# Performance work log

Measured on AMD Instinct MI355X. Metric: run time of the kernel, lower is better.

Reference implementation:

```python
import math
import jax, jax.numpy as jnp
from jax import lax

D_MODEL = 1024
BATCH = 32
SEQ = 2048
DEPTH = 1
DEC_BATCH = 128
DEC_SEQ = 1
PAST_LEN = 8192

N_HEADS_A = 8
HEAD_DIM_A = 64
D_ATTN = N_HEADS_A * HEAD_DIM_A
DILATED_PATTERNS = ((128, 1), (512, 4), (2048, 16))
MAX_WINDOW = 2048
NUM_BUCKETS = 32
MAX_DISTANCE = 2048
N_HEADS_B = 16
HEAD_DIM_B = 64
D_INNER = N_HEADS_B * HEAD_DIM_B
N_SSM_GROUPS = 2
HEADS_PER_GROUP = N_HEADS_B // N_SSM_GROUPS
D_STATE = 128
CONV_WIDTH = 4
SSD_CHUNK = 128
D_XBC = D_INNER + 2 * N_SSM_GROUPS * D_STATE
D_MIX = D_ATTN + D_INNER
D_IN_PROJ = 3 * D_ATTN + D_INNER + D_XBC + N_HEADS_B
N_MEM = 256
N_HEADS_X = 4
HEAD_DIM_X = D_MODEL // N_HEADS_X
D_FF = ((8 * D_MODEL // 3 + 127) // 128) * 128
EPS = 1e-6
NEG_INF = -1e30


def rms_norm(x, g):
    x32 = x.astype(jnp.float32)
    y = x32 * lax.rsqrt(jnp.mean(x32 * x32, axis=-1, keepdims=True) + EPS)
    return (y * g.astype(jnp.float32)).astype(x.dtype)


def swiglu(x, w_gate, w_up, w_down):
    return (jax.nn.silu(x @ w_gate) * (x @ w_up)) @ w_down


def t5_bucket(dist):
    max_exact = NUM_BUCKETS // 2
    d = jnp.maximum(dist, 0)
    df = jnp.maximum(d, 1).astype(jnp.float32)
    large = max_exact + (jnp.log(df / max_exact) / math.log(MAX_DISTANCE / max_exact)
                         * (NUM_BUCKETS - max_exact)).astype(jnp.int32)
    large = jnp.minimum(large, NUM_BUCKETS - 1)
    return jnp.where(d < max_exact, d, large)


def dilated_attn_prompt(q, k, v, rel_bias, window, dilation):
    b, s, h, dh = q.shape
    n_back = window // dilation
    blk = n_back
    ls = s // dilation
    nb = -(-ls // blk)
    lp = nb * blk
    n = b * dilation

    def by_residue(a):
        a = a.reshape(b, ls, dilation, h, dh).transpose(0, 2, 1, 3, 4).reshape(n, ls, h, dh)
        a = jnp.pad(a, ((0, 0), (0, lp - ls), (0, 0), (0, 0)))
        return a.reshape(n, nb, blk, h, dh)

    def with_prev_block(a):
        prev = jnp.concatenate([jnp.zeros_like(a[:, :1]), a[:, :-1]], axis=1)
        return jnp.concatenate([prev, a], axis=2)

    qb = by_residue(q)
    kb = with_prev_block(by_residue(k))
    vb = with_prev_block(by_residue(v))
    qi = jnp.arange(blk)[:, None]
    kj = jnp.arange(2 * blk)[None, :]
    delta = qi + blk - kj
    band = (delta >= 0) & (delta <= n_back)
    exists = (jnp.arange(nb)[:, None, None] > 0) | (kj[None] >= blk)
    mask = band[None] & exists
    bias = jnp.transpose(rel_bias[t5_bucket(delta * dilation)], (2, 0, 1)).astype(jnp.float32)
    scores = jnp.einsum('nbqhd,nbkhd->nbhqk', qb, kb).astype(jnp.float32) * (HEAD_DIM_A ** -0.5)
    scores = jnp.where(mask[None, :, None], scores + bias[None, None], NEG_INF)
    lse = jax.nn.logsumexp(scores, axis=-1)
    p = jnp.exp(scores - lse[..., None])
    o = jnp.einsum('nbhqk,nbkhd->nbqhd', p, vb.astype(jnp.float32))
    o = o.reshape(n, lp, h, dh)[:, :ls]
    lse = jnp.transpose(lse, (0, 1, 3, 2)).reshape(n, lp, h)[:, :ls]
    o = o.reshape(b, dilation, ls, h, dh).transpose(0, 2, 1, 3, 4).reshape(b, s, h, dh)
    lse = lse.reshape(b, dilation, ls, h).transpose(0, 2, 1, 3).reshape(b, s, h)
    return o, lse


def dilated_attn_sample(q, k_all, v_all, rel_bias, window, dilation):
    t = q.shape[1]
    w = k_all.shape[1] - t
    offs = jnp.arange(window // dilation + 1) * dilation
    idx = w + jnp.arange(t)[:, None] - offs[None, :]
    valid = idx >= 0
    idx = jnp.maximum(idx, 0)
    kg = k_all[:, idx]
    vg = v_all[:, idx]
    bias = jnp.transpose(rel_bias[t5_bucket(offs)], (1, 0)).astype(jnp.float32)
    scores = jnp.einsum('bthd,btkhd->bhtk', q, kg).astype(jnp.float32) * (HEAD_DIM_A ** -0.5)
    scores = jnp.where(valid[None, None], scores + bias[None, :, None, :], NEG_INF)
    lse = jax.nn.logsumexp(scores, axis=-1)
    p = jnp.exp(scores - lse[..., None])
    o = jnp.einsum('bhtk,btkhd->bthd', p, vg.astype(jnp.float32))
    return o, jnp.transpose(lse, (0, 2, 1))


def denominator_mixture(outs, lses):
    wts = jax.nn.softmax(jnp.stack(lses, 0), axis=0)
    return jnp.einsum('pblh,pblhd->blhd', wts, jnp.stack(outs, 0))


def ssd_chunked(xs, dt, a, bm, cm, h0):
    b, L, G, E, P = xs.shape
    N = bm.shape[-1]
    Q = min(SSD_CHUNK, L)
    lp = -(-L // Q) * Q
    pad = lp - L
    xs = xs.astype(jnp.float32)
    bm = bm.astype(jnp.float32)
    cm = cm.astype(jnp.float32)
    if pad:
        xs = jnp.pad(xs, ((0, 0), (0, pad), (0, 0), (0, 0), (0, 0)))
        dt = jnp.pad(dt, ((0, 0), (0, pad), (0, 0), (0, 0)))
        bm = jnp.pad(bm, ((0, 0), (0, pad), (0, 0), (0, 0)))
        cm = jnp.pad(cm, ((0, 0), (0, pad), (0, 0), (0, 0)))
    nc = lp // Q
    xdt = (xs * dt[..., None]).reshape(b, nc, Q, G, E, P)
    la = (dt * a[None, None]).reshape(b, nc, Q, G, E).transpose(0, 1, 3, 4, 2)
    a_cs = jnp.cumsum(la, axis=-1)
    bc = bm.reshape(b, nc, Q, G, N)
    cc = cm.reshape(b, nc, Q, G, N)
    causal = jnp.tril(jnp.ones((Q, Q), dtype=bool))
    seg = a_cs[..., :, None] - a_cs[..., None, :]
    lmat = jnp.exp(jnp.where(causal, seg, -jnp.inf))
    cb = jnp.einsum('bclgn,bcsgn->bcgls', cc, bc)
    y_diag = jnp.einsum('bcgls,bcgels,bcsgep->bclgep', cb, lmat, xdt)
    decay_s = jnp.exp(a_cs[..., -1:] - a_cs)
    st = jnp.einsum('bcsgn,bcges,bcsgep->bcgepn', bc, decay_s, xdt)
    chunk_decay = jnp.exp(a_cs[..., -1])

    def step(h, inp):
        st_c, dec_c = inp
        return dec_c[..., None, None] * h + st_c, h

    h_last, h_in = lax.scan(step, h0, (jnp.transpose(st, (1, 0, 2, 3, 4, 5)),
                                       jnp.transpose(chunk_decay, (1, 0, 2, 3))))
    h_in = jnp.transpose(h_in, (1, 0, 2, 3, 4, 5))
    y_off = jnp.einsum('bclgn,bcgepn,bcgel->bclgep', cc, h_in, jnp.exp(a_cs))
    y = (y_diag + y_off).reshape(b, lp, G, E, P)[:, :L]
    return y, h_last


def mamba2_mixer(z, xbc_raw, dt_raw, conv_prev, ssm_prev, conv_w, conv_b, dt_bias, a_log, d_skip, g_ssm):
    b, l, _ = z.shape
    xin = jnp.concatenate([conv_prev.astype(jnp.float32), xbc_raw.astype(jnp.float32)], axis=1)
    new_conv = xin[:, -(CONV_WIDTH - 1):].astype(xbc_raw.dtype)
    xbc = lax.conv_general_dilated(xin, conv_w.astype(jnp.float32)[:, None, :], window_strides=(1,),
                                   padding='VALID', dimension_numbers=('NWC', 'WIO', 'NWC'),
                                   feature_group_count=D_XBC)
    xbc = jax.nn.silu(xbc + conv_b.astype(jnp.float32))
    xs = xbc[..., :D_INNER].reshape(b, l, N_SSM_GROUPS, HEADS_PER_GROUP, HEAD_DIM_B)
    bm = xbc[..., D_INNER:D_INNER + N_SSM_GROUPS * D_STATE].reshape(b, l, N_SSM_GROUPS, D_STATE)
    cm = xbc[..., D_INNER + N_SSM_GROUPS * D_STATE:].reshape(b, l, N_SSM_GROUPS, D_STATE)
    dt = jax.nn.softplus(dt_raw.astype(jnp.float32) + dt_bias.astype(jnp.float32))
    dt = dt.reshape(b, l, N_SSM_GROUPS, HEADS_PER_GROUP)
    a = -jnp.exp(a_log.astype(jnp.float32)).reshape(N_SSM_GROUPS, HEADS_PER_GROUP)
    h0 = ssm_prev.astype(jnp.float32).reshape(b, N_SSM_GROUPS, HEADS_PER_GROUP, HEAD_DIM_B, D_STATE)
    y, h_last = ssd_chunked(xs, dt, a, bm, cm, h0)
    y = y + d_skip.astype(jnp.float32).reshape(N_SSM_GROUPS, HEADS_PER_GROUP)[..., None] * xs
    gate = jax.nn.silu(z.astype(jnp.float32)).reshape(b, l, N_SSM_GROUPS, D_INNER // N_SSM_GROUPS)
    yg = y.reshape(b, l, N_SSM_GROUPS, D_INNER // N_SSM_GROUPS) * gate
    yg = yg * lax.rsqrt(jnp.mean(yg * yg, axis=-1, keepdims=True) + EPS)
    y = yg.reshape(b, l, D_INNER) * g_ssm.astype(jnp.float32)
    return y, new_conv, h_last.reshape(b, N_HEADS_B, HEAD_DIM_B, D_STATE)


def memory_kv(mem, g_mem, w_ck, w_cv):
    b = mem.shape[0]
    m = rms_norm(mem, g_mem)
    mk = (m @ w_ck).reshape(b, N_MEM, N_HEADS_X, HEAD_DIM_X)
    mv = (m @ w_cv).reshape(b, N_MEM, N_HEADS_X, HEAD_DIM_X)
    return mk, mv


def memory_attend(h, mk, mv, w_cq, w_co):
    b, l, _ = h.shape
    q = (h @ w_cq).reshape(b, l, N_HEADS_X, HEAD_DIM_X)
    s = jnp.einsum('blhd,bmhd->bhlm', q, mk).astype(jnp.float32) * (HEAD_DIM_X ** -0.5)
    p = jax.nn.softmax(s, axis=-1)
    o = jnp.einsum('bhlm,bmhd->blhd', p, mv.astype(jnp.float32))
    return o.reshape(b, l, N_HEADS_X * HEAD_DIM_X).astype(h.dtype) @ w_co


def decoder_layer(x, k_prev, v_prev, conv_prev, ssm_prev, mem_k, mem_v, rel_bias,
                  g_ffn1, w1_gate, w1_up, w1_down, g_mix, w_in, conv_w, conv_b, dt_bias, a_log,
                  d_skip, g_ssm, w_out, g_cross, w_cq, w_co, g_ffn2, w2_gate, w2_up, w2_down):
    b, l, _ = x.shape
    x = x + (0.5 * swiglu(rms_norm(x, g_ffn1), w1_gate, w1_up, w1_down)).astype(x.dtype)
    h = rms_norm(x, g_mix)
    proj = h @ w_in
    cuts = [D_ATTN, 2 * D_ATTN, 3 * D_ATTN, 3 * D_ATTN + D_INNER, 3 * D_ATTN + D_INNER + D_XBC]
    q, k, v, z, xbc_raw, dt_raw = jnp.split(proj, cuts, axis=-1)
    q = q.reshape(b, l, N_HEADS_A, HEAD_DIM_A)
    k = k.reshape(b, l, N_HEADS_A, HEAD_DIM_A)
    v = v.reshape(b, l, N_HEADS_A, HEAD_DIM_A)
    if k_prev is None:
        res = [dilated_attn_prompt(q, k, v, rel_bias, wnd, dil) for (wnd, dil) in DILATED_PATTERNS]
        keep = min(MAX_WINDOW, l)
        new_k, new_v = k[:, l - keep:], v[:, l - keep:]
        conv_prev = jnp.zeros((b, CONV_WIDTH - 1, D_XBC), xbc_raw.dtype)
        ssm_prev = jnp.zeros((b, N_HEADS_B, HEAD_DIM_B, D_STATE), jnp.float32)
    else:
        k_all = jnp.concatenate([k_prev.astype(k.dtype), k], axis=1)
        v_all = jnp.concatenate([v_prev.astype(v.dtype), v], axis=1)
        res = [dilated_attn_sample(q, k_all, v_all, rel_bias, wnd, dil) for (wnd, dil) in DILATED_PATTERNS]
        new_k, new_v = k, v
    o_attn = denominator_mixture([r[0] for r in res], [r[1] for r in res]).reshape(b, l, D_ATTN)
    y_ssm, new_conv, new_ssm = mamba2_mixer(z, xbc_raw, dt_raw, conv_prev, ssm_prev, conv_w, conv_b,
# ... rest of the reference not shown
```

## Files before the change

kernel.hip:

```cpp
#include <hip/hip_runtime.h>
#include <cstdio>
#include <cstdint>
namespace pg8 {
#define PG8_LAS __attribute__((address_space(3)))
typedef unsigned short bf16_t;
typedef short bf16x8 __attribute__((ext_vector_type(8)));
typedef float f32x4 __attribute__((ext_vector_type(4)));
typedef unsigned u32x4 __attribute__((ext_vector_type(4)));
constexpr int BM = 256, BK = 64, HALF = 128, HTB = HALF * BK * 2  , STAGE_BYTES = 8 * HTB, NXCD = 8, WGM = 8;

__host__ __device__ __forceinline__ int lds_byte(int r, int c) { const int st = (r >> 4) * 2 + (c >> 5), rr = r & 15, cc = c & 31, ob = rr * 64 + cc * 2; return st * 1024 + (ob ^ (((ob >> 9) & 1) << 5)); }
__host__ __device__ __forceinline__ void stage_rc(int b, int& R, int& C) { const int st = b / 1024, sb = b % 1024, swz = sb ^ (((sb >> 9) & 1) << 5); R = (st >> 1) * 16 + swz / 64; C = (st & 1) * 32 + (swz % 64) / 2; }
__host__ __device__ __forceinline__ int perm32(int rho) { const int n = rho >> 4, i = rho & 15; return 8 * (i >> 2) + 4 * n + (i & 3); }

struct Unit { int pm, pn, koff, ks; };
struct Gemm { const bf16_t* A; const bf16_t* Bt; int M, N, K, lda, ldb; };

struct StaticOrder {
    int nM, nN, nwg, G, c;
    __host__ __device__ void init(int M, int N, int G_, int c_) { nM = M / BM; nN = N / BM; nwg = nM * nN; G = G_; c = c_; }
    __host__ __device__ bool next(int i, Unit& u) const {
        const long L = (long)i * G + c; if (L >= nwg) return false;
        int wgid = (int)L; { const int q = nwg / NXCD, r = nwg % NXCD, xcd = wgid % NXCD, off = wgid / NXCD; wgid = (xcd < r ? xcd * (q + 1) : r * (q + 1) + (xcd - r) * q) + off; }
        const int nig = WGM * nN, gid = wgid / nig, fm = gid * WGM, gsz = (nM - fm) < WGM ? (nM - fm) : WGM;
// ... 468 lines not shown
        unsigned nloc = b.st[0], nx = b.st[1];
        if (nloc == 0u) { xcd_barrier_complete(bar, b.x, nloc, nx); b.st[0] = nloc; b.st[1] = nx; }
        const unsigned old = xb_add(&bar[XB_XSUB(b.x)], 1u);
        const unsigned gen = old / nloc;
        if (old + 1u == (gen + 1u) * nloc) {
            __builtin_amdgcn_fence(__ATOMIC_RELEASE, "agent");
            asm volatile("s_waitcnt vmcnt(0)" ::: "memory");
            const unsigned og = xb_add(&bar[XB_TOP], 1u);
            const unsigned tg = og / nx;
            if (og + 1u == (tg + 1u) * nx) xb_add(&bar[XB_TOPGEN], 1u);
            else XB_SPIN(xb_ld(&bar[XB_TOPGEN]) == tg, bar);
            __builtin_amdgcn_fence(__ATOMIC_ACQUIRE, "agent");
            xb_add(&bar[XB_XGEN(b.x)], 1u);
            asm volatile("s_waitcnt vmcnt(0)" ::: "memory");
        } else {
            XB_SPIN(xb_ld(&bar[XB_XGEN(b.x)]) == gen, bar);
            __builtin_amdgcn_fence(__ATOMIC_ACQUIRE, "agent");
            asm volatile("s_waitcnt vmcnt(0)" ::: "memory");
        }
    }
    __syncthreads();
}

struct Args { const float* in[34]; float* out; unsigned char* ws; int ph_lo, ph_hi, li, pad; };
struct Frame {
    LAS unsigned char* lds; volatile LAS unsigned* MISC; gu32* ctl;
    int tid, lane, wave, vcu, G;
    float* out; unsigned char* ws;
};
#define WSP(T, off) ((T*)(F.ws + (off)))
__device__ __forceinline__ void refresh(Frame& F) { int l; asm volatile("v_mbcnt_lo_u32_b32 %0, -1, 0\n\tv_mbcnt_hi_u32_b32 %0, -1, %0" : "=v"(l)); F.lane = l; F.tid = F.wave * 64 + l; }

__device__ __forceinline__ void tr_item(const float* W, int ldsrc, int ncols, int k0, int n0, bf16* WT, int K, int drow0, const float* gain, int gofs, LAS float* scr, int lane) {
    const int c = lane & 7, rk = lane >> 3;
    const int nn = n0 + 4 * c; const bool okc = nn < ncols; const int nc = okc ? nn : 0;
    f32x4 v[8];
#pragma unroll
    for (int ib = 0; ib < 8; ++ib) v[ib] = *(const GAS f32x4*)(W + (size_t)(k0 + 8 * ib + rk) * ldsrc + nc);
    const int kg = k0 + 8 * c - gofs; const bool useg = gain != nullptr && kg >= 0;
    const float* gp = gain ? gain + max(kg, 0) : W; const f32x4 ga = *(const GAS f32x4*)gp, gb = *(const GAS f32x4*)(gp + 4);
#pragma unroll
    for (int ib = 0; ib < 8; ++ib) { LAS float* d = scr + (8 * ib + rk) * 33 + 4 * c; const f32x4 x = okc ? v[ib] : (f32x4){0.f, 0.f, 0.f, 0.f}; d[0] = x.x; d[1] = x.y; d[2] = x.z; d[3] = x.w; }
    LDS_WAIT(); asm volatile("" ::: "memory");
    const float g0 = useg ? ga.x : 1.f, g1 = useg ? ga.y : 1.f, g2 = useg ? ga.z : 1.f, g3 = useg ? ga.w : 1.f, g4 = useg ? gb.x : 1.f, g5 = useg ? gb.y : 1.f, g6 = useg ? gb.z : 1.f, g7 = useg ? gb.w : 1.f;
#pragma unroll
    for (int j = 0; j < 4; ++j) { const int n = (lane >> 3) + 8 * j; const LAS float* s = scr + (8 * c) * 33 + n;
        v4u o; o.x = pk2(s[0 * 33] * g0, s[1 * 33] * g1); o.y = pk2(s[2 * 33] * g2, s[3 * 33] * g3); o.z = pk2(s[4 * 33] * g4, s[5 * 33] * g5); o.w = pk2(s[6 * 33] * g6, s[7 * 33] * g7);
        *(GAS v4u*)(WT + (size_t)(drow0 + n) * K + k0 + 8 * c) = o; }
    LDS_WAIT(); asm volatile("" ::: "memory");
}
__device__ __forceinline__ bool tr_job(int& r, const float* W, int K, int N, bf16* WT, int mode, int roff, const float* gain, int gofs, LAS float* scr, int lane) {
    const int nblk = (N + 31) / 32, items = (K / 64) * nblk;
    if (r >= items) { r -= items; return false; }
    const int kb = r / nblk, nb = r % nblk, n0 = nb * 32;
    const int drow0 = roff + (mode == 0 ? n0 : 256 * (n0 >> 7) + 128 * (mode - 1) + (n0 & 127));
    tr_item(W, N, N, kb * 64, n0, WT, K, drow0, gain, gofs, scr, lane);
    return true;
}
__device__ __forceinline__ void p0_prologue(Frame& F, const Args& A) {
    LAS float* scr = (LAS float*)(F.lds + RING_OFF + F.wave * 16384);
    const int gw = F.vcu * NWAVES + F.wave, NGW = F.G * NWAVES, lane = F.lane;
    constexpr int I_GU = 16 * 88, I_D = 44 * 32, I_IN = 16 * 129, I_OUT = 24 * 32, I_SQ = 16 * 32;
    constexpr int NITEMS = 4 * I_GU + 2 * I_D + I_IN + I_OUT + 4 * I_SQ;
    for (int it = gw; it < NITEMS; it += NGW) {
        int r = it;
        if (tr_job(r, A.in[11], 1024, 2816, WSP(bf16, WS_W1GU), 1, 0, A.in[10], 0, scr, lane)) continue;
        if (tr_job(r, A.in[12], 1024, 2816, WSP(bf16, WS_W1GU), 2, 0, A.in[10], 0, scr, lane)) continue;
        if (tr_job(r, A.in[13], 2816, 1024, WSP(bf16, WS_W1D), 0, 0, nullptr, 0, scr, lane)) continue;
        if (tr_job(r, A.in[15], 1024, 4112, WSP(bf16, WS_WIN), 0, 0, A.in[14], 0, scr, lane)) continue;
        if (tr_job(r, A.in[22], 1536, 1024, WSP(bf16, WS_WOUT), 0, 0, A.in[21], 512, scr, lane)) continue;
        if (tr_job(r, A.in[27], 1024, 1024, WSP(bf16, WS_WCQ), 0, 0, A.in[26], 0, scr, lane)) continue;
        if (tr_job(r, A.in[28], 1024, 1024, WSP(bf16, WS_WCO), 0, 0, nullptr, 0, scr, lane)) continue;
        if (tr_job(r, A.in[24], 1024, 1024, WSP(bf16, WS_WMEM), 0, 0, A.in[23], 0, scr, lane)) continue;
        if (tr_job(r, A.in[25], 1024, 1024, WSP(bf16, WS_WMEM), 0, 1024, A.in[23], 0, scr, lane)) continue;
        if (tr_job(r, A.in[30], 1024, 2816, WSP(bf16, WS_W2GU), 1, 0, A.in[29], 0, scr, lane)) continue;
        if (tr_job(r, A.in[31], 1024, 2816, WSP(bf16, WS_W2GU), 2, 0, A.in[29], 0, scr, lane)) continue;
        tr_job(r, A.in[32], 2816, 1024, WSP(bf16, WS_W2D), 0, 0, nullptr, 0, scr, lane);
    }
    { GAS v4u* z = (GAS v4u*)(WSP(bf16, WS_WIN) + (size_t)4128 * 1024); const int n16 = (4352 - 4128) * 1024 / 8;
      for (int i = gw * 64 + lane; i < n16; i += NGW * 64) z[i] = (v4u){0u, 0u, 0u, 0u}; }
// ... 142 lines not shown
            asm volatile("" : "+v"(P[0][0]), "+v"(P[0][1]), "+v"(P[1][0]), "+v"(P[1][1]), "+v"(P[2][0]), "+v"(P[2][1]), "+v"(P[3][0]), "+v"(P[3][1]));
            asm volatile("" : "+v"(P[4][0]), "+v"(P[4][1]), "+v"(P[5][0]), "+v"(P[5][1]), "+v"(P[6][0]), "+v"(P[6][1]), "+v"(P[7][0]), "+v"(P[7][1]));
            f32x16 O[8];
#pragma unroll
            for (int dt = 0; dt < 8; ++dt) O[dt] = zero16();
            const LAS unsigned char* vb0 = L + (4 * h + q4) * 512 + 32 * blk + 8 * p4;
            bf16x8 va[4], vb_[4];
#define CX_VREAD(dst, step, d0) do { _Pragma("unroll") for (int j = 0; j < 4; ++j) { const LAS unsigned char* a0 = vb0 + (step) * 8192 + 64 * (((d0) + j) ^ q4); \
                const s16x4 lo = tr_read(a0), hi = tr_read(a0 + 8 * 512); dst[j] = __builtin_shufflevector(lo, hi, 0, 1, 2, 3, 4, 5, 6, 7); } } while (0)
            CX_VREAD(va, 0, 0);
#pragma unroll
            for (int st = 0; st < 16; ++st) {
                CX_VREAD(vb_, st, 4);
                asm volatile("" : "+v"(va[0]), "+v"(va[1]), "+v"(va[2]), "+v"(va[3]));
#pragma unroll
                for (int j = 0; j < 4; ++j) O[j] = MFMA32(P[st >> 1][st & 1], va[j], O[j]);
                if (st < 15) CX_VREAD(va, st + 1, 0);
                asm volatile("" : "+v"(vb_[0]), "+v"(vb_[1]), "+v"(vb_[2]), "+v"(vb_[3]));
#pragma unroll
                for (int j = 0; j < 4; ++j) O[4 + j] = MFMA32(P[st >> 1][st & 1], vb_[j], O[4 + j]);
            }
#undef CX_VREAD
            bf16* ocol = oc + (size_t)(m0 + 4 * h) * 1024 + hx * 256 + r;
#pragma unroll
            for (int dt = 0; dt < 8; ++dt)
#pragma unroll
                for (int i = 0; i < 16; ++i) ocol[(size_t)((i & 3) + 8 * (i >> 2)) * 1024 + 32 * dt] = (bf16)f2bf(O[dt][i]);
        }
    }
    __syncthreads();
}

constexpr size_t WS_PART = WS_QC, WS_LSE = WS_U, WS_SSQP = WS_U + 8 * MiB;
template <int MODE> __device__ __forceinline__ void attn_step(const bf16x8 (&kf)[4], const bf16x8 (&vf)[2][2], const bf16x8 (&qf)[4], const LAS float* tbk, int dl, float& m, float& l, f32x16 (&O)[2]) {
    f32x16 acc = zero16();
#pragma unroll
    for (int ks = 0; ks < 4; ++ks) acc = MFMA32(kf[ks], qf[ks], acc);
    float tmax = -1e30f;
#pragma unroll
    for (int hb = 0; hb < 4; ++hb) {
        const f32x2 b01 = {tbk[-(8 * hb)], tbk[-(8 * hb + 1)]}, b23 = {tbk[-(8 * hb + 2)], tbk[-(8 * hb + 3)]};
        const f32x2 a01 = (f32x2){acc[4 * hb], acc[4 * hb + 1]} + b01, a23 = (f32x2){acc[4 * hb + 2], acc[4 * hb + 3]} + b23;
        float v[4] = {a01.x, a01.y, a23.x, a23.y};
#pragma unroll
        for (int j = 0; j < 4; ++j) { const int ci = j + 8 * hb;
            if (MODE == 1) v[j] = (dl - ci <= 128) ? v[j] : -1e30f;
            else if (MODE == 2) v[j] = (dl - ci >= 0) ? v[j] : -1e30f;
            acc[4 * hb + j] = v[j]; tmax = fmaxf(tmax, v[j]); } }
    tmax = fmaxf(tmax, __shfl_xor(tmax, 32));
    const bool grow = tmax > m + 8.f;
    if (__builtin_amdgcn_ballot_w64(grow) != 0ull) {
        const float mn = grow ? tmax : m, scl = __builtin_amdgcn_exp2f(m - mn); m = mn; l *= scl;
#pragma unroll
        for (int i = 0; i < 16; ++i) { O[0][i] *= scl; O[1][i] *= scl; }
    }
    f32x2 ps = {0.f, 0.f}; const float mv = m;
#pragma unroll
    for (int i2 = 0; i2 < 8; ++i2) { const f32x2 x = (f32x2){acc[2 * i2], acc[2 * i2 + 1]} - mv; f32x2 e; e.x = __builtin_amdgcn_exp2f(x.x); e.y = __builtin_amdgcn_exp2f(x.y); acc[2 * i2] = e.x; acc[2 * i2 + 1] = e.y; ps = ps + e; }
    l += ps.x + ps.y;
#pragma unroll
    for (int s2 = 0; s2 < 2; ++s2) { const bf16x8 pf = PACK_STEP(acc, s2);
        O[0] = MFMA32(vf[s2][0], pf, O[0]); O[1] = MFMA32(vf[s2][1], pf, O[1]); }
}
__device__ __forceinline__ void attn_step_kt(const bf16x8 (&kf)[4], const bf16x8 (&vf)[2][2], const bf16x8 (&qf)[4], const LAS float* tb0, int d0, int kt, float& m, float& l, f32x16 (&O)[2]) {
    const LAS float* tbk = tb0 - 32 * kt; const int dl = d0 - 32 * kt;
    if (kt == 0) attn_step<1>(kf, vf, qf, tbk, dl, m, l, O); else if (kt == 4) attn_step<2>(kf, vf, qf, tbk, dl, m, l, O); else attn_step<0>(kf, vf, qf, tbk, dl, m, l, O);
}
template <bool FUSE>
__device__ __forceinline__ void attn_mfma_phase(Frame& F, const Args& A, const int u0, const int u1) {
    const int w = F.wave;
    LAS float* tab = (LAS float*)(F.lds + RING_OFF);
    LAS unsigned char* kl = F.lds + RING_OFF + 20480 + w * 8704;
    LAS unsigned char* vl = kl + 4608;
    const bf16* qb = WSP(bf16, WS_QB); const bf16* kb = WSP(bf16, WS_KB); const bf16* vb = WSP(bf16, WS_VB);
    bf16* part = WSP(bf16, WS_PART); float* lsep = WSP(float, WS_LSE); const float* relb = A.in[9]; bf16* mixo = WSP(bf16, WS_MIX);
    __syncthreads();
    for (int idx = F.tid; idx < 3 * 8 * 192; idx += 512) { const int p = idx / (8 * 192), rem = idx % (8 * 192), hh = rem / 192, d = min(max(rem % 192 - 32, 0), 128); tab[idx] = relb[t5_bucket(d << (2 * p)) * 8 + hh] * 1.44269504f; }
    __syncthreads();
    for (int u = u0 + F.vcu; u < u1; u += F.G) {
        const int p = u >> 9, v = u & 511, lg = 2 * p, b = v >> 4, w2 = v & 15, nbk = w2 >> lg, rcls = w2 & ((1 << lg) - 1);
        const size_t tokbase = (size_t)b * SEQ + rcls;
        const LAS float* tb = tab + (p * 8 + w) * 192 + 32;
        for (int pr = 0; pr < 2; ++pr) {
            int lane = F.lane; asm volatile("" : "+v"(lane));
            const int r = lane & 31, h = lane >> 5, q4 = (lane & 15) >> 2, p4 = lane & 3, blk = (lane >> 4) & 1, vxor = ((q4 >> 1) & 1) << 6;
            const int i0 = 128 * nbk + 64 * pr, jbase = i0 - 128, amin = jbase >= 0 ? 0 : ((-jbase) >> 5);
            const int d0 = 128 + r - 4 * h; const LAS float* tb0 = tb + d0;
            const int skey = lane >> 3, sc16 = lane & 7; const size_t hoff = (size_t)w * 64 + sc16 * 8;
            v4u ka[4], va[4];
            { const int j0 = jbase + 32 * amin;
#pragma unroll
              for (int i = 0; i < 4; ++i) { const size_t g = (tokbase + ((size_t)(j0 + skey + 8 * i) << lg)) * 512 + hoff; ka[i] = *(const GAS v4u*)(kb + g); va[i] = *(const GAS v4u*)(vb + g); } }
            bf16x8 qfa[4], qfb[4];
            { const bf16* qrow = qb + (tokbase + ((size_t)(i0 + r) << lg)) * 512 + w * 64 + 8 * h; const size_t qstep = ((size_t)32 << lg) * 512;
#pragma unroll
              for (int ks = 0; ks < 4; ++ks) { qfa[ks] = *(const GAS bf16x8*)(qrow + 16 * ks); qfb[ks] = *(const GAS bf16x8*)(qrow + qstep + 16 * ks); } }
            float ma = -1e30f, la = 0.f, mb = -1e30f, lb = 0.f; f32x16 Oa[2], Ob[2]; Oa[0] = zero16(); Oa[1] = zero16(); Ob[0] = zero16(); Ob[1] = zero16();
#pragma unroll 1
            for (int a = amin; a < 6; ++a) {
                {
                    asm volatile("" ::: "memory");
#pragma unroll
                    for (int i = 0; i < 4; ++i) { const int key = skey + 8 * i;
                        *(LAS v4u*)(kl + key * 144 + sc16 * 16) = ka[i];
                        *(LAS v4u*)(vl + key * 128 + ((sc16 * 16) ^ (((key >> 1) & 1) << 6))) = va[i]; }
                    if (a < 5) { const int j1 = jbase + 32 * (a + 1);
#pragma unroll
                        for (int i = 0; i < 4; ++i) { const size_t g = (tokbase + ((size_t)(j1 + skey + 8 * i) << lg)) * 512 + hoff; ka[i] = *(const GAS v4u*)(kb + g); va[i] = *(const GAS v4u*)(vb + g); } }
                    asm volatile("s_waitcnt lgkmcnt(0)" ::: "memory");
                    bf16x8 kf[4], vf[2][2];
#pragma unroll
                    for (int ks = 0; ks < 4; ++ks) kf[ks] = *(const LAS bf16x8*)(kl + r * 144 + (2 * ks + h) * 16);
#pragma unroll
                    for (int s2 = 0; s2 < 2; ++s2)
#pragma unroll
                        for (int dt = 0; dt < 2; ++dt) { const LAS unsigned char* a0 = vl + (16 * s2 + 4 * h + q4) * 128 + ((64 * dt + 32 * blk + 8 * p4) ^ vxor);
                            const s16x4 lo = tr_read(a0), hi = tr_read(a0 + 8 * 128); vf[s2][dt] = __builtin_shufflevector(lo, hi, 0, 1, 2, 3, 4, 5, 6, 7); }
                    if (a < 5) attn_step_kt(kf, vf, qfa, tb0, d0, a, ma, la, Oa);
                    if (a > 0) attn_step_kt(kf, vf, qfb, tb0, d0, a - 1, mb, lb, Ob);
                    asm volatile("s_waitcnt lgkmcnt(0)" ::: "memory");
                }
            }
            if constexpr (FUSE) {
                v2u pa[2][2][8]; float l0[2], l1[2];
#pragma unroll
                for (int sb = 0; sb < 2; ++sb) { const size_t tok = tokbase + ((size_t)(i0 + 32 * sb + r) << lg);
                    const bf16* p0 = part + tok * 512 + w * 64 + 4 * h; const bf16* p1 = p0 + (size_t)TP * 512;
                    l0[sb] = lsep[tok * 8 + w]; l1[sb] = lsep[((size_t)TP + tok) * 8 + w];
#pragma unroll
                    for (int dt = 0; dt < 2; ++dt)
#pragma unroll
                        for (int g = 0; g < 4; ++g) { pa[sb][0][dt * 4 + g] = *(const GAS v2u*)(p0 + 32 * dt + 8 * g); pa[sb][1][dt * 4 + g] = *(const GAS v2u*)(p1 + 32 * dt + 8 * g); } }
#pragma unroll
                for (int sb = 0; sb < 2; ++sb) {
                    float lsum = sb ? lb : la; const float mm = sb ? mb : ma; lsum += __shfl_xor(lsum, 32);
                    const float l2 = (mm + __builtin_amdgcn_logf(lsum)) * 0.69314718f;
                    const float mx = fmaxf(l0[sb], fmaxf(l1[sb], l2)); float e0 = __expf(l0[sb] - mx), e1 = __expf(l1[sb] - mx), e2 = __expf(l2 - mx);
                    const float invs = 1.f / (e0 + e1 + e2); e0 *= invs; e1 *= invs; e2 *= invs / lsum;
                    const size_t tok = tokbase + ((size_t)(i0 + 32 * sb + r) << lg);
                    bf16* orow = mixo + tok * 1536 + w * 64 + 4 * h;
#pragma unroll
                    for (int dt = 0; dt < 2; ++dt)
#pragma unroll
                        for (int g = 0; g < 4; ++g) { const f32x16& O = sb ? Ob[dt] : Oa[dt]; const v2u a = pa[sb][0][dt * 4 + g], c = pa[sb][1][dt * 4 + g];
                            v2u x; x.x = cvtpk(e0 * __uint_as_float(a.x << 16) + e1 * __uint_as_float(c.x << 16) + e2 * O[4 * g], e0 * __uint_as_float(a.x & 0xffff0000u) + e1 * __uint_as_float(c.x & 0xffff0000u) + e2 * O[4 * g + 1]);
                            x.y = cvtpk(e0 * __uint_as_float(a.y << 16) + e1 * __uint_as_float(c.y << 16) + e2 * O[4 * g + 2], e0 * __uint_as_float(a.y & 0xffff0000u) + e1 * __uint_as_float(c.y & 0xffff0000u) + e2 * O[4 * g + 3]);
                            *(GAS v2u*)(orow + 32 * dt + 8 * g) = x; }
                }
            } else
#pragma unroll
            for (int sb = 0; sb < 2; ++sb) {
                float lsum = sb ? lb : la; const float mm = sb ? mb : ma; lsum += __shfl_xor(lsum, 32);
                const float inv = 1.f / lsum;
                const size_t tok = tokbase + ((size_t)(i0 + 32 * sb + r) << lg);
                bf16* orow = part + ((size_t)p * TP + tok) * 512 + w * 64 + 4 * h;
#pragma unroll
                for (int dt = 0; dt < 2; ++dt)
#pragma unroll
                    for (int g = 0; g < 4; ++g) { const f32x16& O = sb ? Ob[dt] : Oa[dt]; v2u x; x.x = cvtpk(O[4 * g] * inv, O[4 * g + 1] * inv); x.y = cvtpk(O[4 * g + 2] * inv, O[4 * g + 3] * inv);
                        *(GAS v2u*)(orow + 32 * dt + 8 * g) = x; }
                if (h == 0) lsep[((size_t)p * TP + tok) * 8 + w] = (mm + __builtin_amdgcn_logf(lsum)) * 0.69314718f;
            }
        }
    }
    __syncthreads();
}

constexpr int SSP = 272;
constexpr int SS_CN = 0, SS_BN = 34816, SS_BTD = 69632, SS_XT = 104448, SS_HB = 121856, SS_ACS = 139264;
static_assert(SS_ACS + 2 * 1536 <= LDSCTL_OFF, "SSD LDS map");

__device__ __forceinline__ void unpack8x2(const v4u w, f32x2 (&f)[4]) {
    f[0] = (f32x2){__uint_as_float(w.x << 16), __uint_as_float(w.x & 0xffff0000u)}; f[1] = (f32x2){__uint_as_float(w.y << 16), __uint_as_float(w.y & 0xffff0000u)};
    f[2] = (f32x2){__uint_as_float(w.z << 16), __uint_as_float(w.z & 0xffff0000u)}; f[3] = (f32x2){__uint_as_float(w.w << 16), __uint_as_float(w.w & 0xffff0000u)};
}
__device__ __forceinline__ f32x2 silu2(f32x2 v) { const f32x2 t = v * -1.44269504f; f32x2 e; e.x = __builtin_amdgcn_exp2f(t.x); e.y = __builtin_amdgcn_exp2f(t.y); const f32x2 d = e + 1.0f; f32x2 r; r.x = __builtin_amdgcn_rcpf(d.x); r.y = __builtin_amdgcn_rcpf(d.y); return v * r; }
constexpr size_t WS_BCC = 1455 * MiB;
__device__ __forceinline__ void bc_conv_prepass(Frame& F, const Args& A) {
    const bf16* xbc = WSP(bf16, WS_XBC); bf16* bcc = WSP(bf16, WS_BCC); const float* conv_w = A.in[16]; const float* conv_b = A.in[17];
    const int nthr = F.G * 512;
    for (int sidx = F.vcu * 512 + F.tid; sidx < (TP / 8) * 64; sidx += nthr) {
        const int cg = sidx & 63, rb = sidx >> 6, colg = 1024 + 8 * cg, row = rb * 8, t0 = row & 2047;
// ... 276 lines not shown
    Frame F;
    F.lds = (LAS unsigned char*)lds; F.MISC = (volatile LAS unsigned*)(F.lds + MISC_OFF);
    F.wave = __builtin_amdgcn_readfirstlane(threadIdx.x >> 6); refresh(F);
    F.G = gridDim.x; { const int bx = blockIdx.x; F.vcu = (F.G % 8 == 0) ? (bx % 8) * (F.G / 8) + bx / 8 : bx; }
    F.out = args.out; F.ws = args.ws; F.ctl = (gu32*)(args.ws + WS_CTL);
    for (int u = F.tid; u < (LDS_BYTES - LDSCTL_OFF) / 4; u += NWAVES * 64) ((LAS unsigned*)(F.lds + LDSCTL_OFF))[u] = 0u;
    __syncthreads();
    XcdBarrier bar; bar.bar = (unsigned*)(F.ctl + CW_BAR); bar.x = 0; bar.st = nullptr;
    if (!MK_SPLIT) bar = xcd_barrier_post((unsigned*)(F.ctl + CW_BAR), F.MISC + 8, F.tid == 0);
    const int lo = args.ph_lo, hi = args.ph_hi;
#define IN(k) (lo <= (k) && (k) < hi)
#define SEAM(k) do { if (IN(k) && IN((k) + 1)) { refresh(F); xcd_barrier(bar, F.tid == 0); } } while (0)
    const int gw = F.vcu * NWAVES + F.wave, NGW = F.G * NWAVES;
    float* out = args.out;

    if (IN(0)) { refresh(F); p0_prologue(F, args); } SEAM(0);
    if (IN(1)) { refresh(F); pg8::Gemm g{WSP(bf16, WS_XB), WSP(bf16, WS_W1GU), TP, 2 * DFF, 1024, 1024, 1024}; pg8::StaticOrder S; S.init(TP, 2 * DFF, F.G, (int)blockIdx.x);
        pg8::EpiGateUp E{WSP(bf16, WS_U), WSP(float, WS_RQ0)};
        pg8::gemm_phase<pg8::EpiGateUp, pg8::StaticOrder, PG8_ALIGN, PG8_SP2>(F.lds + RING_OFF, g, S, E, F.wave);
        SAMPLE_SPLIT(pg8::EpiGateUp, E, g, 4, 0); } SEAM(1);
    if (IN(2)) { refresh(F); pg8::Gemm g{WSP(bf16, WS_U), WSP(bf16, WS_W1D), TP, 1024, DFF, DFF, DFF}; pg8::StaticOrder S; S.init(TP, 1024, F.G, (int)blockIdx.x);
        pg8::EpiResid E{WSP(bf16, WS_XB), 0.5f, WSP(float, WS_RQ1), nullptr, nullptr};
        pg8::gemm_phase<pg8::EpiResid, pg8::StaticOrder, PG8_ALIGN, PG8_SP2>(F.lds + RING_OFF, g, S, E, F.wave);
        SAMPLE_SPLIT(pg8::EpiResid, E, g, 11, 1); } SEAM(2);
    if (IN(3)) { refresh(F); pg8::Gemm g{WSP(bf16, WS_XB), WSP(bf16, WS_WIN), TP, NINP, 1024, 1024, 1024}; pg8::StaticOrder S; S.init(TP, NINP, F.G, (int)blockIdx.x);
        pg8::EpiInProj E{WSP(float, WS_RQ1), WSP(bf16, WS_QB), WSP(bf16, WS_KB), WSP(bf16, WS_VB), WSP(bf16, WS_ZG), WSP(bf16, WS_XBC), WSP(float, WS_DTB), args.in[18],
                         out + O_WKP, out + O_WVP, out + O_CVP, out + O_WKS, out + O_WVS, out + O_CVS};
        pg8::gemm_phase<pg8::EpiInProj, pg8::StaticOrder, PG8_ALIGN, PG8_SP2>(F.lds + RING_OFF, g, S, E, F.wave);
        SAMPLE_SPLIT(pg8::EpiInProj, E, g, 4, 2); } SEAM(3);
    if (IN(4)) { refresh(F);
        for (int v = gw; v < TS * NHB; v += NGW) ssd_sample_wave(F, args, v);
        for (int v = gw; v < TS * NHA; v += NGW) attn_sample_wave(F, args, v);
        bc_conv_prepass(F, args);
        attn_mfma_phase<false>(F, args, 0, 1024);
        refresh(F); xcd_barrier(bar, F.tid == 0);
        refresh(F);
        attn_mfma_phase<true>(F, args, 1024, 1536);
        refresh(F);
        for (int u = blockIdx.x; u < NB * NHB; u += F.G) { const int b = u >> 4, hd = u & 15; ssd_mfma_unit(F, args, b, hd, out + O_SSP + (size_t)u * 8192); }
    } SEAM(4);
    if (IN(5)) { refresh(F); bf16* mix = WSP(bf16, WS_MIX); const float* ssqp = WSP(float, WS_SSQP);
        { float* rs2 = WSP(float, WS_RS2);
          for (int m0 = gw * 2; m0 < TP; m0 += 2 * NGW) { const int m = m0 + (F.lane >> 5);
              float pv = ssqp[(size_t)m * 32 + (F.lane & 31)]; pv += __shfl_xor(pv, 1); pv += __shfl_xor(pv, 2); pv += __shfl_xor(pv, 4); pv += __shfl_xor(pv, 8);
              if ((F.lane & 15) == 0) rs2[2 * (size_t)m + ((F.lane >> 4) & 1)] = rsqrtf(pv * (1.f / 512.f) + EPS); } }
        for (int m = TP + gw; m < MROWS; m += NGW) {
            GAS v4u* p = (GAS v4u*)(mix + (size_t)m * 1536 + 512) + F.lane; v4u w0 = p[0], w1 = p[64];
            float pv = ssqp[(size_t)m * 32 + (F.lane & 31)]; pv += __shfl_xor(pv, 1); pv += __shfl_xor(pv, 2); pv += __shfl_xor(pv, 4); pv += __shfl_xor(pv, 8);
            const float s0 = rsqrtf(rdlane(pv, 0) * (1.f / 512.f) + EPS), s1 = rsqrtf(rdlane(pv, 16) * (1.f / 512.f) + EPS);
            float f[8]; unpack8(w0, f); v4u o; o.x = pk2(f[0] * s0, f[1] * s0); o.y = pk2(f[2] * s0, f[3] * s0); o.z = pk2(f[4] * s0, f[5] * s0); o.w = pk2(f[6] * s0, f[7] * s0); p[0] = o;
            unpack8(w1, f); o.x = pk2(f[0] * s1, f[1] * s1); o.y = pk2(f[2] * s1, f[3] * s1); o.z = pk2(f[4] * s1, f[5] * s1); o.w = pk2(f[6] * s1, f[7] * s1); p[64] = o;
        }
    } SEAM(5);
    if (IN(6)) { refresh(F); pg8::Gemm g{WSP(bf16, WS_MIX), WSP(bf16, WS_WOUT), TP, 1024, DMIX, DMIX, DMIX}; pg8::StaticOrder S; S.init(TP, 1024, F.G, (int)blockIdx.x);
        pg8::EpiResidKS EK{WSP(bf16, WS_XB), WSP(float, WS_RQ2), WSP(float, WS_RS2)};
        pg8::gemm_phase<pg8::EpiResidKS, pg8::StaticOrder, PG8_ALIGN, PG8_SP2>(F.lds + RING_OFF, g, S, EK, F.wave);
        pg8::EpiResid E{WSP(bf16, WS_XB), 1.0f, WSP(float, WS_RQ2), nullptr, nullptr};
        SAMPLE_SPLIT(pg8::EpiResid, E, g, 6, 3); } SEAM(6);
    if (IN(7)) { refresh(F);
        { pg8::Gemm g{WSP(bf16, WS_XB), WSP(bf16, WS_WCQ), TP, 1024, 1024, 1024, 1024}; pg8::StaticOrder S; S.init(TP, 1024, F.G, (int)blockIdx.x);
          pg8::EpiScale E{WSP(bf16, WS_QC), 1024, WSP(float, WS_RQ2), 0.0625f};
          pg8::gemm_phase<pg8::EpiScale, pg8::StaticOrder, PG8_ALIGN, PG8_SP2>(F.lds + RING_OFF, g, S, E, F.wave);
          SAMPLE_SPLIT(pg8::EpiScale, E, g, 4, 4); }
        { pg8::Gemm g{WSP(bf16, WS_MEMB), WSP(bf16, WS_WMEM), NB * NMEM, 2048, 1024, 1024, 1024}; pg8::StaticOrder S; S.init(NB * NMEM, 2048, F.G, (int)blockIdx.x);
          pg8::EpiMemKV E{WSP(float, WS_RMEM), out + O_MKP, out + O_MVP, WSP(bf16, WS_MKB), WSP(bf16, WS_MVB)};
          pg8::gemm_phase<pg8::EpiMemKV, pg8::StaticOrder, PG8_ALIGN, PG8_SP2>(F.lds + RING_OFF, g, S, E, F.wave); }
    } SEAM(7);
    if (IN(8)) { refresh(F); for (int pr = blockIdx.x; pr < TS * 4 / 2; pr += F.G) cross_sample_block(F, args, pr);
        cross_mfma_phase(F); } SEAM(8);
    if (IN(9)) { refresh(F); pg8::Gemm g{WSP(bf16, WS_OC), WSP(bf16, WS_WCO), TP, 1024, 1024, 1024, 1024}; pg8::StaticOrder S; S.init(TP, 1024, F.G, (int)blockIdx.x);
        pg8::EpiResid E{WSP(bf16, WS_XB), 1.0f, WSP(float, WS_RQ3), nullptr, nullptr};
        pg8::gemm_phase<pg8::EpiResid, pg8::StaticOrder, PG8_ALIGN, PG8_SP2>(F.lds + RING_OFF, g, S, E, F.wave);
        SAMPLE_SPLIT(pg8::EpiResid, E, g, 4, 5); } SEAM(9);
    if (IN(10)) { refresh(F); pg8::Gemm g{WSP(bf16, WS_XB), WSP(bf16, WS_W2GU), TP, 2 * DFF, 1024, 1024, 1024}; pg8::StaticOrder S; S.init(TP, 2 * DFF, F.G, (int)blockIdx.x);
// ... 50 lines not shown
```

Baseline: 4.406 ms.

## Unfuse dilated-attention branch combine into a separate post-barrier merge pass

All three dilation patterns now run in one attention MFMA loop that writes partial outputs and LSEs. A new pass at the start of phase 5 merges the three partials into the mix buffer, replacing the fused combine that ran in a second attention sweep after an inter-XCD barrier. The attention step takes the mask mode as a runtime value instead of a template parameter. The weight-transpose prologue now loads scalars per column and applies the gain before the LDS stage. This removes a barrier-split phase and the load imbalance between the two sweeps, in exchange for an extra read and write of the partial outputs.

```diff
diff --git a/kernel.hip b/kernel.hip
--- a/kernel.hip
+++ b/kernel.hip
@@ -524,20 +524,19 @@
 __device__ __forceinline__ void refresh(Frame& F) { int l; asm volatile("v_mbcnt_lo_u32_b32 %0, -1, 0\n\tv_mbcnt_hi_u32_b32 %0, -1, %0" : "=v"(l)); F.lane = l; F.tid = F.wave * 64 + l; }
 
 __device__ __forceinline__ void tr_item(const float* W, int ldsrc, int ncols, int k0, int n0, bf16* WT, int K, int drow0, const float* gain, int gofs, LAS float* scr, int lane) {
-    const int c = lane & 7, rk = lane >> 3;
-    const int nn = n0 + 4 * c; const bool okc = nn < ncols; const int nc = okc ? nn : 0;
-    f32x4 v[8];
-#pragma unroll
-    for (int ib = 0; ib < 8; ++ib) v[ib] = *(const GAS f32x4*)(W + (size_t)(k0 + 8 * ib + rk) * ldsrc + nc);
-    const int kg = k0 + 8 * c - gofs; const bool useg = gain != nullptr && kg >= 0;
-    const float* gp = gain ? gain + max(kg, 0) : W; const f32x4 ga = *(const GAS f32x4*)gp, gb = *(const GAS f32x4*)(gp + 4);
-#pragma unroll
-    for (int ib = 0; ib < 8; ++ib) { LAS float* d = scr + (8 * ib + rk) * 33 + 4 * c; const f32x4 x = okc ? v[ib] : (f32x4){0.f, 0.f, 0.f, 0.f}; d[0] = x.x; d[1] = x.y; d[2] = x.z; d[3] = x.w; }
+    const int nn = n0 + (lane & 31); const bool okc = nn < ncols; const int nc = okc ? nn : ncols - 1;
+    const float* gp = gain ? gain : W;
+#pragma unroll
+    for (int ib = 0; ib < 4; ++ib) { float v[8], gv[8];
+#pragma unroll
+        for (int j = 0; j < 8; ++j) { const int kk = 2 * (8 * ib + j) + (lane >> 5), k = k0 + kk; v[j] = W[(size_t)k * ldsrc + nc]; gv[j] = gp[max(k - gofs, 0)]; }
+#pragma unroll
+        for (int j = 0; j < 8; ++j) { const int kk = 2 * (8 * ib + j) + (lane >> 5), k = k0 + kk; float x = okc ? v[j] : 0.f; if (gain && k >= gofs) x *= gv[j]; scr[kk * 33 + (lane & 31)] = x; } }
     LDS_WAIT(); asm volatile("" ::: "memory");
-    const float g0 = useg ? ga.x : 1.f, g1 = useg ? ga.y : 1.f, g2 = useg ? ga.z : 1.f, g3 = useg ? ga.w : 1.f, g4 = useg ? gb.x : 1.f, g5 = useg ? gb.y : 1.f, g6 = useg ? gb.z : 1.f, g7 = useg ? gb.w : 1.f;
+    const int c = lane & 7;
 #pragma unroll
     for (int j = 0; j < 4; ++j) { const int n = (lane >> 3) + 8 * j; const LAS float* s = scr + (8 * c) * 33 + n;
-        v4u o; o.x = pk2(s[0 * 33] * g0, s[1 * 33] * g1); o.y = pk2(s[2 * 33] * g2, s[3 * 33] * g3); o.z = pk2(s[4 * 33] * g4, s[5 * 33] * g5); o.w = pk2(s[6 * 33] * g6, s[7 * 33] * g7);
+        v4u o; o.x = pk2(s[0 * 33], s[1 * 33]); o.y = pk2(s[2 * 33], s[3 * 33]); o.z = pk2(s[4 * 33], s[5 * 33]); o.w = pk2(s[6 * 33], s[7 * 33]);
         *(GAS v4u*)(WT + (size_t)(drow0 + n) * K + k0 + 8 * c) = o; }
     LDS_WAIT(); asm volatile("" ::: "memory");
 }
@@ -746,21 +745,25 @@
 }
 
 constexpr size_t WS_PART = WS_QC, WS_LSE = WS_U, WS_SSQP = WS_U + 8 * MiB;
-template <int MODE> __device__ __forceinline__ void attn_step(const bf16x8 (&kf)[4], const bf16x8 (&vf)[2][2], const bf16x8 (&qf)[4], const LAS float* tbk, int dl, float& m, float& l, f32x16 (&O)[2]) {
+__device__ __forceinline__ void attn_step(const bf16x8 (&kf)[4], const bf16x8 (&vf)[2][2], const bf16x8 (&qf)[4], const LAS float* tbk, int dl, const int mode, float& m, float& l, f32x16 (&O)[2]) {
     f32x16 acc = zero16();
 #pragma unroll
     for (int ks = 0; ks < 4; ++ks) acc = MFMA32(kf[ks], qf[ks], acc);
-    float tmax = -1e30f;
 #pragma unroll
     for (int hb = 0; hb < 4; ++hb) {
         const f32x2 b01 = {tbk[-(8 * hb)], tbk[-(8 * hb + 1)]}, b23 = {tbk[-(8 * hb + 2)], tbk[-(8 * hb + 3)]};
         const f32x2 a01 = (f32x2){acc[4 * hb], acc[4 * hb + 1]} + b01, a23 = (f32x2){acc[4 * hb + 2], acc[4 * hb + 3]} + b23;
-        float v[4] = {a01.x, a01.y, a23.x, a23.y};
-#pragma unroll
-        for (int j = 0; j < 4; ++j) { const int ci = j + 8 * hb;
-            if (MODE == 1) v[j] = (dl - ci <= 128) ? v[j] : -1e30f;
-            else if (MODE == 2) v[j] = (dl - ci >= 0) ? v[j] : -1e30f;
-            acc[4 * hb + j] = v[j]; tmax = fmaxf(tmax, v[j]); } }
+        acc[4 * hb] = a01.x; acc[4 * hb + 1] = a01.y; acc[4 * hb + 2] = a23.x; acc[4 * hb + 3] = a23.y; }
+    if (mode == 1) {
+#pragma unroll
+        for (int i = 0; i < 16; ++i) { const int ci = (i & 3) + 8 * (i >> 2); acc[i] = (dl - ci <= 128) ? acc[i] : -1e30f; }
+    } else if (mode == 2) {
+#pragma unroll
+        for (int i = 0; i < 16; ++i) { const int ci = (i & 3) + 8 * (i >> 2); acc[i] = (dl - ci >= 0) ? acc[i] : -1e30f; }
+    }
+    float tmax = -1e30f;
+#pragma unroll
+    for (int i = 0; i < 16; ++i) tmax = fmaxf(tmax, acc[i]);
     tmax = fmaxf(tmax, __shfl_xor(tmax, 32));
     const bool grow = tmax > m + 8.f;
     if (__builtin_amdgcn_ballot_w64(grow) != 0ull) {
@@ -778,20 +781,19 @@
 }
 __device__ __forceinline__ void attn_step_kt(const bf16x8 (&kf)[4], const bf16x8 (&vf)[2][2], const bf16x8 (&qf)[4], const LAS float* tb0, int d0, int kt, float& m, float& l, f32x16 (&O)[2]) {
     const LAS float* tbk = tb0 - 32 * kt; const int dl = d0 - 32 * kt;
-    if (kt == 0) attn_step<1>(kf, vf, qf, tbk, dl, m, l, O); else if (kt == 4) attn_step<2>(kf, vf, qf, tbk, dl, m, l, O); else attn_step<0>(kf, vf, qf, tbk, dl, m, l, O);
-}
-template <bool FUSE>
-__device__ __forceinline__ void attn_mfma_phase(Frame& F, const Args& A, const int u0, const int u1) {
+    attn_step(kf, vf, qf, tbk, dl, kt == 0 ? 1 : (kt == 4 ? 2 : 0), m, l, O);
+}
+__device__ __forceinline__ void attn_mfma_phase(Frame& F, const Args& A) {
     const int w = F.wave;
     LAS float* tab = (LAS float*)(F.lds + RING_OFF);
     LAS unsigned char* kl = F.lds + RING_OFF + 20480 + w * 8704;
     LAS unsigned char* vl = kl + 4608;
     const bf16* qb = WSP(bf16, WS_QB); const bf16* kb = WSP(bf16, WS_KB); const bf16* vb = WSP(bf16, WS_VB);
-    bf16* part = WSP(bf16, WS_PART); float* lsep = WSP(float, WS_LSE); const float* relb = A.in[9]; bf16* mixo = WSP(bf16, WS_MIX);
+    bf16* part = WSP(bf16, WS_PART); float* lsep = WSP(float, WS_LSE); const float* relb = A.in[9];
     __syncthreads();
     for (int idx = F.tid; idx < 3 * 8 * 192; idx += 512) { const int p = idx / (8 * 192), rem = idx % (8 * 192), hh = rem / 192, d = min(max(rem % 192 - 32, 0), 128); tab[idx] = relb[t5_bucket(d << (2 * p)) * 8 + hh] * 1.44269504f; }
     __syncthreads();
-    for (int u = u0 + F.vcu; u < u1; u += F.G) {
+    for (int u = F.vcu; u < 1536; u += F.G) {
         const int p = u >> 9, v = u & 511, lg = 2 * p, b = v >> 4, w2 = v & 15, nbk = w2 >> lg, rcls = w2 & ((1 << lg) - 1);
         const size_t tokbase = (size_t)b * SEQ + rcls;
         const LAS float* tb = tab + (p * 8 + w) * 192 + 32;
@@ -835,33 +837,6 @@
                     asm volatile("s_waitcnt lgkmcnt(0)" ::: "memory");
                 }
             }
-            if constexpr (FUSE) {
-                v2u pa[2][2][8]; float l0[2], l1[2];
-#pragma unroll
-                for (int sb = 0; sb < 2; ++sb) { const size_t tok = tokbase + ((size_t)(i0 + 32 * sb + r) << lg);
-                    const bf16* p0 = part + tok * 512 + w * 64 + 4 * h; const bf16* p1 = p0 + (size_t)TP * 512;
-                    l0[sb] = lsep[tok * 8 + w]; l1[sb] = lsep[((size_t)TP + tok) * 8 + w];
-#pragma unroll
-                    for (int dt = 0; dt < 2; ++dt)
-#pragma unroll
-                        for (int g = 0; g < 4; ++g) { pa[sb][0][dt * 4 + g] = *(const GAS v2u*)(p0 + 32 * dt + 8 * g); pa[sb][1][dt * 4 + g] = *(const GAS v2u*)(p1 + 32 * dt + 8 * g); } }
-#pragma unroll
-                for (int sb = 0; sb < 2; ++sb) {
-                    float lsum = sb ? lb : la; const float mm = sb ? mb : ma; lsum += __shfl_xor(lsum, 32);
-                    const float l2 = (mm + __builtin_amdgcn_logf(lsum)) * 0.69314718f;
-                    const float mx = fmaxf(l0[sb], fmaxf(l1[sb], l2)); float e0 = __expf(l0[sb] - mx), e1 = __expf(l1[sb] - mx), e2 = __expf(l2 - mx);
-                    const float invs = 1.f / (e0 + e1 + e2); e0 *= invs; e1 *= invs; e2 *= invs / lsum;
-                    const size_t tok = tokbase + ((size_t)(i0 + 32 * sb + r) << lg);
-                    bf16* orow = mixo + tok * 1536 + w * 64 + 4 * h;
-#pragma unroll
-                    for (int dt = 0; dt < 2; ++dt)
-#pragma unroll
-                        for (int g = 0; g < 4; ++g) { const f32x16& O = sb ? Ob[dt] : Oa[dt]; const v2u a = pa[sb][0][dt * 4 + g], c = pa[sb][1][dt * 4 + g];
-                            v2u x; x.x = cvtpk(e0 * __uint_as_float(a.x << 16) + e1 * __uint_as_float(c.x << 16) + e2 * O[4 * g], e0 * __uint_as_float(a.x & 0xffff0000u) + e1 * __uint_as_float(c.x & 0xffff0000u) + e2 * O[4 * g + 1]);
-                            x.y = cvtpk(e0 * __uint_as_float(a.y << 16) + e1 * __uint_as_float(c.y << 16) + e2 * O[4 * g + 2], e0 * __uint_as_float(a.y & 0xffff0000u) + e1 * __uint_as_float(c.y & 0xffff0000u) + e2 * O[4 * g + 3]);
-                            *(GAS v2u*)(orow + 32 * dt + 8 * g) = x; }
-                }
-            } else
 #pragma unroll
             for (int sb = 0; sb < 2; ++sb) {
                 float lsum = sb ? lb : la; const float mm = sb ? mb : ma; lsum += __shfl_xor(lsum, 32);
@@ -1204,14 +1179,26 @@
         for (int v = gw; v < TS * NHB; v += NGW) ssd_sample_wave(F, args, v);
         for (int v = gw; v < TS * NHA; v += NGW) attn_sample_wave(F, args, v);
         bc_conv_prepass(F, args);
-        attn_mfma_phase<false>(F, args, 0, 1024);
+        attn_mfma_phase(F, args);
         refresh(F); xcd_barrier(bar, F.tid == 0);
-        refresh(F);
-        attn_mfma_phase<true>(F, args, 1024, 1536);
         refresh(F);
         for (int u = blockIdx.x; u < NB * NHB; u += F.G) { const int b = u >> 4, hd = u & 15; ssd_mfma_unit(F, args, b, hd, out + O_SSP + (size_t)u * 8192); }
     } SEAM(4);
     if (IN(5)) { refresh(F); bf16* mix = WSP(bf16, WS_MIX); const float* ssqp = WSP(float, WS_SSQP);
+        { const bf16* part = WSP(bf16, WS_PART); const float* lsep = WSP(float, WS_LSE); const int hd = F.lane >> 3;
+          for (int m0 = gw; m0 < TP; m0 += 4 * NGW) {
+              v4u pa[4][3]; float ls[4][3];
+#pragma unroll
+              for (int q = 0; q < 4; ++q) { const int m = min(m0 + q * NGW, TP - 1);
+#pragma unroll
+                  for (int p = 0; p < 3; ++p) { ls[q][p] = lsep[((size_t)p * TP + m) * 8 + hd]; pa[q][p] = *(const GAS v4u*)(part + ((size_t)p * TP + m) * 512 + F.lane * 8); } }
+#pragma unroll
+              for (int q = 0; q < 4; ++q) { const int m = m0 + q * NGW; if (m >= TP) continue;
+                  const float mx = fmaxf(ls[q][0], fmaxf(ls[q][1], ls[q][2])); float e0 = __expf(ls[q][0] - mx), e1 = __expf(ls[q][1] - mx), e2 = __expf(ls[q][2] - mx); const float inv = 1.f / (e0 + e1 + e2); e0 *= inv; e1 *= inv; e2 *= inv;
+                  float a[8], bq[8], c[8]; unpack8(pa[q][0], a); unpack8(pa[q][1], bq); unpack8(pa[q][2], c);
+                  v4u o; o.x = pk2(e0 * a[0] + e1 * bq[0] + e2 * c[0], e0 * a[1] + e1 * bq[1] + e2 * c[1]); o.y = pk2(e0 * a[2] + e1 * bq[2] + e2 * c[2], e0 * a[3] + e1 * bq[3] + e2 * c[3]);
+                  o.z = pk2(e0 * a[4] + e1 * bq[4] + e2 * c[4], e0 * a[5] + e1 * bq[5] + e2 * c[5]); o.w = pk2(e0 * a[6] + e1 * bq[6] + e2 * c[6], e0 * a[7] + e1 * bq[7] + e2 * c[7]);
+                  *(GAS v4u*)(mix + (size_t)m * 1536 + F.lane * 8) = o; } } }
         { float* rs2 = WSP(float, WS_RS2);
           for (int m0 = gw * 2; m0 < TP; m0 += 2 * NGW) { const int m = m0 + (F.lane >> 5);
               float pv = ssqp[(size_t)m * 32 + (F.lane & 31)]; pv += __shfl_xor(pv, 1); pv += __shfl_xor(pv, 2); pv += __shfl_xor(pv, 4); pv += __shfl_xor(pv, 8);
```

New measurement: 4.387 ms. No clear change (-0.4%).
